# Performance work log

Measured on AMD Instinct MI355X. Metric: run time of the kernel, lower is better.

## Reference

```python
import math
import jax, jax.numpy as jnp
from jax import lax

D_MODEL = 1024
BATCH = 8
SEQ = 4096
DEPTH = 2

CTX_LEN = 256
GRID_W = 64
N_HEADS = 8
QK_NOPE = 64
QK_ROPE = 32
V_DIM = 64
Q_LORA = 256
KV_LORA = 256
ROPE_THETA = 10000.0
Q_BLOCK = 128
ATTN_SCALE = 1.0 / math.sqrt(QK_NOPE + QK_ROPE)
CONV_WIDTH = 512
CONV_K = 3
S5_WIDTH = 512
S5_GROUP = 16
S5_GROUPS = S5_WIDTH // S5_GROUP
S5_STATE = 64
DT_MIN = 1e-3
DT_MAX = 1e-1
N_BRANCH = 3
D_FF = 4 * D_MODEL
EPS = 1e-6
OFF_Q = 0
OFF_KV = OFF_Q + Q_LORA
OFF_PE = OFF_KV + KV_LORA
OFF_CB = OFF_PE + QK_ROPE
OFF_CC = OFF_CB + CONV_WIDTH
OFF_CX = OFF_CC + CONV_WIDTH
OFF_S5 = OFF_CX + CONV_WIDTH
OFF_G = OFF_S5 + S5_WIDTH
IN_COLS = OFF_G + N_BRANCH * D_MODEL


def rms_norm(x, g):
    xf = x.astype(jnp.float32)
    y = xf * lax.rsqrt(jnp.mean(xf * xf, axis=-1, keepdims=True) + EPS)
    return (y * g.astype(jnp.float32)).astype(x.dtype)


def modulate(x, shift, scale):
    return x * (1 + scale) + shift


def squared_relu_mlp(x, w1, w2):
    return jnp.square(jax.nn.relu(x @ w1)) @ w2


def axial_rope_tables(n_tokens, dtype):
    rows = n_tokens // GRID_W
    row = jnp.repeat(jnp.arange(rows), GRID_W)
    col = jnp.tile(jnp.arange(GRID_W), rows)
    pos = jnp.stack([row, col], axis=-1).astype(jnp.float32)
    n_freq = QK_ROPE // 4
    inv = ROPE_THETA ** (-jnp.arange(n_freq, dtype=jnp.float32) / n_freq)
    ang = pos[:, :, None, None] * inv[None, None, None, :]
    ang = jnp.broadcast_to(ang, (n_tokens, 2, 2, n_freq)).reshape(n_tokens, QK_ROPE)
    return jnp.cos(ang).astype(dtype), jnp.sin(ang).astype(dtype)


def apply_rope(x, cos, sin):
    xr = x.reshape(x.shape[:-1] + (2, 2, QK_ROPE // 4))
    rot = jnp.concatenate([-xr[..., 1:, :], xr[..., :1, :]], axis=-2).reshape(x.shape)
    return x * cos + rot * sin


def mla_queries(z_q, q_norm, w_uq, rope):
    b, n, _ = z_q.shape
    q = (rms_norm(z_q, q_norm) @ w_uq).reshape(b, n, N_HEADS, QK_NOPE + QK_ROPE).transpose(0, 2, 1, 3)
    q_nope, q_pe = q[..., :QK_NOPE], q[..., QK_NOPE:]
    if rope is not None:
        q_pe = apply_rope(q_pe, rope[0], rope[1])
    return jnp.concatenate([q_nope, q_pe], axis=-1)


def mla_keys_values(z_kv, z_pe, kv_norm, w_ukv, rope):
    b, n, _ = z_kv.shape
    kv = (rms_norm(z_kv, kv_norm) @ w_ukv).reshape(b, n, N_HEADS, QK_NOPE + V_DIM).transpose(0, 2, 1, 3)
    k_nope, v = kv[..., :QK_NOPE], kv[..., QK_NOPE:]
    k_pe = z_pe[:, None]
    if rope is not None:
        k_pe = apply_rope(k_pe, rope[0], rope[1])
    k = jnp.concatenate([k_nope, jnp.broadcast_to(k_pe, (b, N_HEADS, n, QK_ROPE))], axis=-1)
    return k, v


def softmax_attend(q, k, v):
    s = jnp.einsum('bhqd,bhkd->bhqk', q, k).astype(jnp.float32) * ATTN_SCALE
    p = jax.nn.softmax(s, axis=-1).astype(v.dtype)
    return jnp.einsum('bhqk,bhkd->bhqd', p, v)


def blocked_attend(q, k, v):
    b, h, n, dk = q.shape
    nb = n // Q_BLOCK
    qb = q.reshape(b, h, nb, Q_BLOCK, dk).transpose(2, 0, 1, 3, 4)
    ob = lax.map(lambda qi: softmax_attend(qi, k, v), qb)
    return ob.transpose(1, 2, 0, 3, 4).reshape(b, h, n, V_DIM)


def merge_heads(o):
    b, h, n, d = o.shape
    return o.transpose(0, 2, 1, 3).reshape(b, n, h * d)


def short_conv(z_b, z_c, z_x, conv_w, conv_w_out):
    u = z_c * z_x
    n = u.shape[1]
    pad = CONV_K // 2
    up = jnp.pad(u, ((0, 0), (pad, pad), (0, 0)))
    y = up[:, 0:n] * conv_w[0]
    for j in range(1, CONV_K):
        y = y + up[:, j:j + n] * conv_w[j]
    return (z_b * y) @ conv_w_out


def cmul(ar, ai, br, bi):
    return ar * br - ai * bi, ar * bi + ai * br


def s5_discretise(a_re, a_im, log_dt, b_re, b_im):
    dt = jnp.exp(log_dt.astype(jnp.float32))[:, None]
    a_re = a_re.astype(jnp.float32)
    a_im = a_im.astype(jnp.float32)
    mag = jnp.exp(dt * a_re)
    ab_re, ab_im = mag * jnp.cos(dt * a_im), mag * jnp.sin(dt * a_im)
    den = a_re * a_re + a_im * a_im
    nr, ni = ab_re - 1.0, ab_im
    f_re = (nr * a_re + ni * a_im) / den
    f_im = (ni * a_re - nr * a_im) / den
    bb_re, bb_im = cmul(f_re[..., None], f_im[..., None], b_re.astype(jnp.float32), b_im.astype(jnp.float32))
    return ab_re, ab_im, bb_re, bb_im


def diag_scan(ab_re, ab_im, b_re, b_im):
    n = b_re.shape[1]
    a_re = jnp.broadcast_to(ab_re, (1, n) + ab_re.shape)
    a_im = jnp.broadcast_to(ab_im, (1, n) + ab_im.shape)

    def combine(e1, e2):
        a1r, a1i, b1r, b1i = e1
        a2r, a2i, b2r, b2i = e2
        ar, ai = cmul(a2r, a2i, a1r, a1i)
        br, bi = cmul(a2r, a2i, b1r, b1i)
        return ar, ai, br + b2r, bi + b2i

    _, _, s_re, s_im = lax.associative_scan(combine, (a_re, a_im, b_re, b_im), axis=1)
    return s_re, s_im


def s5_direction(u_c, u_l, a_re, a_im, log_dt, b_re, b_im, c_re, c_im, reverse, need_ctx_out):
    ab_re, ab_im, bb_re, bb_im = s5_discretise(a_re, a_im, log_dt, b_re, b_im)
    c_re = c_re.astype(jnp.float32)
    c_im = c_im.astype(jnp.float32)

    def flip(t):
        return t[:, ::-1] if reverse else t

    def drive(u):
        return jnp.einsum('blgc,gpc->blgp', u, bb_re), jnp.einsum('blgc,gpc->blgp', u, bb_im)

    def readout(s_re, s_im):
        return jnp.einsum('gcp,blgp->blgc', c_re, s_re) - jnp.einsum('gcp,blgp->blgc', c_im, s_im)

    bc_re, bc_im = drive(flip(u_c))
    sc_re, sc_im = diag_scan(ab_re, ab_im, bc_re, bc_im)
    i_re, i_im = cmul(ab_re, ab_im, sc_re[:, -1], sc_im[:, -1])
    bl_re, bl_im = drive(flip(u_l))
    bl_re = bl_re.at[:, 0].add(i_re)
    bl_im = bl_im.at[:, 0].add(i_im)
    sl_re, sl_im = diag_scan(ab_re, ab_im, bl_re, bl_im)
    y_l = flip(readout(sl_re, sl_im))
    y_c = flip(readout(sc_re, sc_im)) if need_ctx_out else None
    return y_l, y_c


def s5_branch(u_c, u_l, a_re, a_im, log_dt, b_re, b_im, c_re, c_im, s5_d, w_glu, need_ctx_out):
    dtype = u_l.dtype

    def groups(u):
        return u.astype(jnp.float32).reshape(u.shape[0], u.shape[1], S5_GROUPS, S5_GROUP)

    gc, gl = groups(u_c), groups(u_l)
    d = s5_d.astype(jnp.float32).reshape(S5_GROUPS, S5_GROUP)
    y_l = d * gl
    y_c = d * gc if need_ctx_out else None
    for direction in range(2):
        yl_d, yc_d = s5_direction(gc, gl, a_re[direction], a_im[direction], log_dt[direction],
                                  b_re[direction], b_im[direction], c_re[direction], c_im[direction],
                                  direction == 1, need_ctx_out)
        y_l = y_l + yl_d
        if need_ctx_out:
            y_c = y_c + yc_d

    def glu(y):
        z = jax.nn.gelu(y.reshape(y.shape[0], y.shape[1], S5_WIDTH)).astype(dtype) @ w_glu
        return z[..., :D_MODEL] * jax.nn.sigmoid(z[..., D_MODEL:])

    return glu(y_l), (glu(y_c) if need_ctx_out else None)


def gated_merge(z_gate, y_att, y_conv, y_s5, w_out):
    b, n, _ = z_gate.shape
    g = jax.nn.sigmoid(z_gate).reshape(b, n, N_BRANCH, D_MODEL)
    return (g[:, :, 0] * y_att + g[:, :, 1] * y_conv + g[:, :, 2] * y_s5) @ w_out


def token_mixers(xn, hn, w_in, q_norm, w_uq, kv_norm, w_ukv, w_o, conv_w, conv_w_out,
                 a_re, a_im, log_dt, b_re, b_im, c_re, c_im, s5_d, w_glu, w_out, rope, need_ctx_out):
    zx = xn @ w_in
    if need_ctx_out:
        zh = hn @ w_in
        zh_kvpe, zh_s5 = zh[..., OFF_KV:OFF_CB], zh[..., OFF_S5:OFF_G]
    else:
        zh_kvpe = hn @ w_in[:, OFF_KV:OFF_CB]
        zh_s5 = hn @ w_in[:, OFF_S5:OFF_G]
    k_c, v_c = mla_keys_values(zh_kvpe[..., :KV_LORA], zh_kvpe[..., KV_LORA:], kv_norm, w_ukv, None)
    k_x, v_x = mla_keys_values(zx[..., OFF_KV:OFF_PE], zx[..., OFF_PE:OFF_CB], kv_norm, w_ukv, rope)
    q_x = mla_queries(zx[..., OFF_Q:OFF_KV], q_norm, w_uq, rope)
    k_all = jnp.concatenate([k_c, k_x], axis=2)
    v_all = jnp.concatenate([v_c, v_x], axis=2)
    att_x = merge_heads(blocked_attend(q_x, k_all, v_all)) @ w_o
    conv_x = short_conv(zx[..., OFF_CB:OFF_CC], zx[..., OFF_CC:OFF_CX], zx[..., OFF_CX:OFF_S5], conv_w, conv_w_out)
    s5_x, s5_h = s5_branch(zh_s5, zx[..., OFF_S5:OFF_G], a_re, a_im, log_dt, b_re, b_im, c_re, c_im,
                           s5_d, w_glu, need_ctx_out)
    y_x = gated_merge(zx[..., OFF_G:], att_x, conv_x, s5_x, w_out)
    if not need_ctx_out:
        return y_x, None
    q_h = mla_queries(zh[..., OFF_Q:OFF_KV], q_norm, w_uq, None)
    att_h = merge_heads(softmax_attend(q_h, k_c, v_c)) @ w_o
    conv_h = short_conv(zh[..., OFF_CB:OFF_CC], zh[..., OFF_CC:OFF_CX], zh[..., OFF_CX:OFF_S5], conv_w, conv_w_out)
    y_h = gated_merge(zh[..., OFF_G:], att_h, conv_h, s5_h, w_out)
    return y_x, y_h


def setup_inputs(seed: int = 0) -> dict:
    key = jax.random.key(seed)
    ks = jax.random.split(key, 32)
    f32 = jnp.float32

    def nrm(k, shape, scale):
        return jax.random.normal(k, shape, f32) * scale

    def gain(k, shape):
        return 1.0 + 0.02 * jax.random.normal(k, shape, f32)

    n_idx = jnp.arange(S5_STATE, dtype=f32)
    s5_a_re = -0.5 + 0.01 * jax.random.normal(ks[14], (DEPTH, 2, S5_GROUPS, S5_STATE), f32)
    s5_a_im = math.pi * n_idx + 0.01 * jax.random.normal(ks[15], (DEPTH, 2, S5_GROUPS, S5_STATE), f32)
    s5_log_dt = jax.random.uniform(ks[16], (DEPTH, 2, S5_GROUPS), f32, math.log(DT_MIN), math.log(DT_MAX))
    return {
        'x': nrm(ks[0], (BATCH, SEQ, D_MODEL), 1.0),
        'c': nrm(ks[1], (BATCH, D_MODEL), 1.0),
        'ctx': nrm(ks[2], (BATCH, CTX_LEN, D_MODEL), 1.0),
        'c_ctx': nrm(ks[3], (D_MODEL,), 1.0),
# ... rest of the reference not shown
```

## Files before the change

kernel.hip:

```cpp
#include <hip/hip_runtime.h>
#include <hip/hip_cooperative_groups.h>
#include <stdint.h>
#include <cstdio>
namespace cg = cooperative_groups;

typedef unsigned short bf16_t;
typedef short bf16x8 __attribute__((ext_vector_type(8)));
typedef float f32x4 __attribute__((ext_vector_type(4)));
typedef unsigned u32x4 __attribute__((ext_vector_type(4)));
typedef unsigned u32x2 __attribute__((ext_vector_type(2)));
#define DEV __device__ __forceinline__

constexpr int MLAT = 32768, MCTX = 2048, MALL = 34816;
constexpr int LDZ = 2816, ZQ = 0, ZKV = 256, ZCB = 512, ZCC = 1024, ZCX = 1536, ZS5 = 2048, ZPE = 2560;
constexpr int ZCV = 0, ZAO = 512, ZS5A = 1024, ZMG = 1536;
constexpr int NKEY = 4352;
constexpr int NCH = 1088;
constexpr float EPSN = 1e-6f;

constexpr size_t OFF_MOD  = 0;
constexpr size_t OFF_ROPE = OFF_MOD + 2ull * 9 * 6144 * 4;
constexpr size_t OFF_KTAB = OFF_ROPE + 4096;
constexpr size_t OFF_XC   = OFF_KTAB + 32ull * 2 * 32 * 256 * 4;
constexpr size_t OFF_S    = OFF_XC + 2048ull * 1024 * 4;
// ... 493 lines not shown
  it -= 128;
  if (it < 128) { cvt_tile(p.conv_w_out + (size_t)l * 512 * 1024, 512, 1024, (bf16_t*)(ws + OFF_WC), 0, nullptr, it / 8, it % 8, smem); return; }
  it -= 128;
  if (it < 256) { cvt_tile(p.w_glu + (size_t)l * 512 * 2048, 512, 2048, (bf16_t*)(ws + OFF_WGLU), 0, nullptr, it / 8, it % 8, smem); return; }
  it -= 256;
  if (it < 256) { cvt_tile(p.w_out + (size_t)l * 1024 * 1024, 1024, 1024, (bf16_t*)(ws + OFF_WOUT), 0, nullptr, it / 16, it % 16, smem); return; }
  it -= 256;
  if (it < 1024) { cvt_tile(p.w1 + (size_t)l * 1024 * 4096, 1024, 4096, (bf16_t*)(ws + OFF_W1), 0, nullptr, it / 16, it % 16, smem); return; }
  it -= 1024;
  cvt_tile(p.w2 + (size_t)l * 4096 * 1024, 4096, 1024, (bf16_t*)(ws + OFF_W2), 0, nullptr, it / 64, it % 64, smem);
}
constexpr int N_CVT = 4400;

struct Disc { double dt; float are, aim, fre, fim; };
DEV Disc s5_disc(const P& p, int l, int dir, int g, int pp) {
  Disc d; const int gi = (l * 2 + dir) * 32 + g;
  d.dt = (double)expf(p.log_dt[gi]); d.are = p.a_re[gi * 64 + pp]; d.aim = p.a_im[gi * 64 + pp];
  const float mag = __expf((float)(d.dt * (double)d.are)); float sn, cs; sincos_d(d.dt * (double)d.aim, sn, cs);
  const float abr = mag * cs, abi = mag * sn, den = d.are * d.are + d.aim * d.aim, nr = abr - 1.0f, ni = abi;
  d.fre = (nr * d.are + ni * d.aim) / den; d.fim = (ni * d.are - nr * d.aim) / den;
  return d;
}
DEV float2 cpow(const Disc& d, int e) {
  const float mag = __expf((float)((double)e * d.dt * (double)d.are)); float sn, cs; sincos_d((double)e * d.dt * (double)d.aim, sn, cs);
  return make_float2(mag * cs, mag * sn);
}
DEV float2 cmulf(float2 a, float2 b) { return make_float2(a.x * b.x - a.y * b.y, a.x * b.y + a.y * b.x); }

DEV void ktab_item(const P& p, int l, int it, char* smem) {
  const int tid = get_tid();
  const int lb = it & 7, dir = (it >> 3) & 1, g = it >> 4, gi = (l * 2 + dir) * 32 + g;
  smem += vboff();
  float2* CW = (float2*)smem;
  float2* BB = (float2*)(smem + 32768);
  float2* WL = (float2*)(smem + 40960);
  float2* FL = (float2*)(smem + 43008);
  {
    const int li = tid >> 6, pp = tid & 63;
    const Disc d = s5_disc(p, l, dir, g, pp);
    WL[tid] = cpow(d, lb * 4 + li);
    if (li == 0) FL[pp] = make_float2(d.fre, d.fim);
  }
  __syncthreads();
  for (int e = tid; e < 4096; e += 256) {
    const int li = e >> 10, co = (e >> 6) & 15, pp = e & 63;
    const float2 c = make_float2(p.c_re[((size_t)gi * 16 + co) * 64 + pp], p.c_im[((size_t)gi * 16 + co) * 64 + pp]);
    CW[e] = cmulf(c, WL[li * 64 + pp]);
  }
  for (int e = tid; e < 1024; e += 256) {
    const int pp = e >> 4;
    const float2 b = make_float2(p.b_re[(size_t)gi * 1024 + e], p.b_im[(size_t)gi * 1024 + e]);
    BB[e] = cmulf(FL[pp], b);
  }
  __syncthreads();
  float* ktab = (float*)(p.ws + OFF_KTAB);
  const int co = tid >> 4, ci = tid & 15;
#pragma unroll
  for (int li = 0; li < 4; ++li) {
    float acc = 0.f;
    for (int pp = 0; pp < 64; ++pp) { const float2 cw = CW[(li * 16 + co) * 64 + pp], bb = BB[pp * 16 + ci]; acc += cw.x * bb.x - cw.y * bb.y; }
    ktab[(((size_t)g * 2 + dir) * 32 + lb * 4 + li) * 256 + co * 16 + ci] = acc;
  }
  __syncthreads();
}
DEV void ef_item(const P& p, int l, int it) {
  const int g = it >> 4, id = (it & 15) * 256 + get_tid();
  const int t = id & 31, pp = (id >> 5) & 63, dir = id >> 11, gi = (l * 2 + dir) * 32 + g;
  const Disc d = s5_disc(p, l, dir, g, pp);
  const float2 we = cpow(d, dir == 0 ? t + 1 : 32 - t), wf = cpow(d, dir == 0 ? 31 - t : t);
  unsigned* Et = (unsigned*)(p.ws + OFF_ET) + (size_t)g * 512 * 128;
  bf16_t* Ft = (bf16_t*)(p.ws + OFF_FT) + (size_t)g * 256 * 512;
#pragma unroll
  for (int c = 0; c < 16; ++c) {
    const float2 cc = make_float2(p.c_re[((size_t)gi * 16 + c) * 64 + pp], p.c_im[((size_t)gi * 16 + c) * 64 + pp]);
    const float2 cw = cmulf(cc, we);
    Et[(size_t)(t * 16 + c) * 128 + dir * 64 + pp] = pk_bf16(cw.x, -cw.y);
  }
  const float2 f = make_float2(d.fre, d.fim);
  unsigned fr[8], fi[8];
#pragma unroll
  for (int c2 = 0; c2 < 8; ++c2) {
    const size_t bi = ((size_t)gi * 64 + pp) * 16 + c2 * 2;
    const float2 v0 = cmulf(wf, cmulf(f, make_float2(p.b_re[bi], p.b_im[bi])));
    const float2 v1 = cmulf(wf, cmulf(f, make_float2(p.b_re[bi + 1], p.b_im[bi + 1])));
    fr[c2] = pk_bf16(v0.x, v1.x); fi[c2] = pk_bf16(v0.y, v1.y);
  }
  u32x4* r0 = (u32x4*)(Ft + (size_t)(dir * 128 + pp * 2) * 512 + t * 16);
  u32x4* r1 = (u32x4*)(Ft + (size_t)(dir * 128 + pp * 2 + 1) * 512 + t * 16);
  r0[0] = (u32x4){fr[0], fr[1], fr[2], fr[3]}; r0[1] = (u32x4){fr[4], fr[5], fr[6], fr[7]};
  r1[0] = (u32x4){fi[0], fi[1], fi[2], fi[3]}; r1[1] = (u32x4){fi[4], fi[5], fi[6], fi[7]};
}
DEV void mt_item(const P& p, int l, int it) {
  const int g = it >> 7, id = (it & 127) * 256 + get_tid();
  const int k8 = id & 63, n = id >> 6, ti = k8 >> 1, ci0 = (k8 & 1) * 8, to = n >> 4, co = n & 15;
  const float* ktab = (const float*)(p.ws + OFF_KTAB);
  float v[8];
  if (to != ti) {
    const int dir = to > ti ? 0 : 1, lag = to > ti ? to - ti : ti - to;
    const f32x4* s = (const f32x4*)(ktab + (((size_t)g * 2 + dir) * 32 + lag) * 256 + co * 16 + ci0);
    const f32x4 a = s[0], b = s[1];
    v[0] = a[0]; v[1] = a[1]; v[2] = a[2]; v[3] = a[3]; v[4] = b[0]; v[5] = b[1]; v[6] = b[2]; v[7] = b[3];
  } else {
    const f32x4* s0 = (const f32x4*)(ktab + (((size_t)g * 2 + 0) * 32) * 256 + co * 16 + ci0);
    const f32x4* s1 = (const f32x4*)(ktab + (((size_t)g * 2 + 1) * 32) * 256 + co * 16 + ci0);
    const f32x4 a = s0[0] + s1[0], b = s0[1] + s1[1];
    v[0] = a[0]; v[1] = a[1]; v[2] = a[2]; v[3] = a[3]; v[4] = b[0]; v[5] = b[1]; v[6] = b[2]; v[7] = b[3];
    const float dd = p.s5_d[l * 512 + g * 16 + co];
#pragma unroll
    for (int e = 0; e < 8; ++e) if (ci0 + e == co) v[e] += dd;
  }
  u32x4 w; w.x = pk_bf16(v[0], v[1]); w.y = pk_bf16(v[2], v[3]); w.z = pk_bf16(v[4], v[5]); w.w = pk_bf16(v[6], v[7]);
  *(u32x4*)((bf16_t*)(p.ws + OFF_MT) + ((size_t)g * 512 + n) * 512 + k8 * 8) = w;
}

DEV void norm_rows(const P& p, const float* lat, const float* ctxp, int nrows, const float* gain, const float* modl, int ishift, int iscale) {
  const int lane = get_tid() & 63, wid = get_tid() >> 6;
  bf16_t* XN = (bf16_t*)(p.ws + OFF_XN);
  for (int item = vbid(); item < nrows / 8; item += vgrid()) {
    const int row0 = item * 8 + wid * 2;
    f32x4 v[2][4]; float ss[2];
#pragma unroll
    for (int q = 0; q < 2; ++q) {
      const int row = row0 + q;
      const float* src = row < MLAT ? lat + (size_t)row * 1024 : ctxp + (size_t)(row - MLAT) * 1024;
#pragma unroll
      for (int i = 0; i < 4; ++i) v[q][i] = ((const f32x4*)src)[lane + 64 * i];
    }
#pragma unroll
    for (int q = 0; q < 2; ++q) {
      float s = 0.f;
#pragma unroll
      for (int i = 0; i < 4; ++i) s += v[q][i][0] * v[q][i][0] + v[q][i][1] * v[q][i][1] + v[q][i][2] * v[q][i][2] + v[q][i][3] * v[q][i][3];
      ss[q] = wave_sum(s);
    }
#pragma unroll
    for (int q = 0; q < 2; ++q) {
      const int row = row0 + q, bi = row < MLAT ? row >> 12 : 8;
      const float rstd = rsqrtf(ss[q] * (1.0f / 1024.0f) + EPSN);
      const float* msh = modl + ((size_t)bi * 6 + ishift) * 1024; const float* msc = modl + ((size_t)bi * 6 + iscale) * 1024;
#pragma unroll
      for (int i = 0; i < 4; ++i) {
        const int col = (lane + 64 * i) * 4;
        const f32x4 g = *(const f32x4*)(gain + col), sh = *(const f32x4*)(msh + col), sc = *(const f32x4*)(msc + col);
        const f32x4 y = v[q][i] * rstd * g * (sc + 1.0f) + sh;
        *(u32x2*)(XN + (size_t)row * 1024 + col) = (u32x2){pk_bf16(y[0], y[1]), pk_bf16(y[2], y[3])};
      }
    }
  }
}
DEV void ph_final(const P& p) {
  const int lane = get_tid() & 63, wid = get_tid() >> 6;
  for (int item = vbid(); item < MLAT / 8; item += vgrid()) {
    const int row0 = item * 8 + wid * 2;
    f32x4 v[2][4]; float ss[2];
#pragma unroll
    for (int q = 0; q < 2; ++q)
#pragma unroll
      for (int i = 0; i < 4; ++i) v[q][i] = ((const f32x4*)(p.out + (size_t)(row0 + q) * 1024))[lane + 64 * i];
#pragma unroll
    for (int q = 0; q < 2; ++q) {
      float s = 0.f;
#pragma unroll
      for (int i = 0; i < 4; ++i) s += v[q][i][0] * v[q][i][0] + v[q][i][1] * v[q][i][1] + v[q][i][2] * v[q][i][2] + v[q][i][3] * v[q][i][3];
      ss[q] = wave_sum(s);
    }
#pragma unroll
    for (int q = 0; q < 2; ++q) {
      const float rstd = rsqrtf(ss[q] * (1.0f / 1024.0f) + EPSN);
#pragma unroll
      for (int i = 0; i < 4; ++i) { const int col = (lane + 64 * i) * 4; const f32x4 g = *(const f32x4*)(p.norm_final + col); ((f32x4*)(p.out + (size_t)(row0 + q) * 1024))[lane + 64 * i] = v[q][i] * rstd * g; }
    }
  }
}

DEV void ph_prep(const P& p, int l, char* smem) {
  for (int r_ = 0, nr_ = rounds_of(N_CVT); r_ < nr_; ++r_) { int it = vbid() + r_ * vgrid(); it = it < N_CVT ? it : N_CVT - 1; cvt_item(p, l, it, smem); }
  for (int r_ = 0, nr_ = rounds_of(512); r_ < nr_; ++r_) { int it = vbid() + r_ * vgrid(); it = it < 512 ? it : 511; ktab_item(p, l, it, smem); }
  for (int it = vbid(); it < 512; it += vgrid()) ef_item(p, l, it);
  { float* ssq = (float*)(p.ws + OFF_SSQ); const int step = vgrid() * 256; int i = vbid() * 256 + get_tid();
#pragma unroll
    for (int e = 0; e < 4; ++e) { if (i < MALL * 2) ssq[i] = 0.f; i += step; } }
  const float* modl = (const float*)(p.ws + OFF_MOD) + (size_t)l * 9 * 6144;
  if (l == 0) norm_rows(p, p.x, p.ctx, MALL, p.norm_mix, modl, 0, 1);
  else norm_rows(p, p.out, (const float*)(p.ws + OFF_XC), MALL, p.norm_mix + 1024, modl, 0, 1);
}

DEV void ph_in(const P& p, int l, char* smem) {
  for (int it = vbid(); it < 4096; it += vgrid()) mt_item(p, l, it);
}

DEV void rms_rows(const bf16_t* zb, int row0, int rmax, float* srstd) {
  const int tid = get_tid(), r = tid >> 1, half = tid & 1;
  int row = row0 + r; row = row < rmax ? row : rmax - 1;
  const u32x4* q = (const u32x4*)(zb + (size_t)row * LDZ + half * 128);
  float ss = 0.f;
#pragma unroll 4
  for (int i = 0; i < 16; ++i) {
    const u32x4 w = q[i];
    ss += bflo(w.x) * bflo(w.x) + bfhi(w.x) * bfhi(w.x) + bflo(w.y) * bflo(w.y) + bfhi(w.y) * bfhi(w.y) + bflo(w.z) * bflo(w.z) + bfhi(w.z) * bfhi(w.z) + bflo(w.w) * bflo(w.w) + bfhi(w.w) * bfhi(w.w);
  }
  ss += __shfl_xor(ss, 1);
  if (!half) srstd[r] = rsqrtf(ss * (1.0f / 256.0f) + EPSN);
  __syncthreads();
}

DEV void ph_mid(const P& p, int l, bool need, char* smem) {
  const int tid = get_tid(), lane = tid & 63, wid = tid >> 6, wm = wid >> 1, wn = wid & 1, l15 = lane & 15, lq = lane >> 4;
  bf16_t* Z = (bf16_t*)(p.ws + OFF_Z);
  bf16_t* Qb = (bf16_t*)(p.ws + OFF_Q); bf16_t* Kb = (bf16_t*)(p.ws + OFF_K); bf16_t* Vt = (bf16_t*)(p.ws + OFF_VT);
  float* srstd = (float*)(smem + 65536) + (vboff() >> 2);
  const float2* rope = (const float2*)(p.ws + OFF_ROPE);
  for (int it = vbid(); it < MALL / 16; it += vgrid()) {
    const int row = it * 16 + (tid >> 4), e = tid & 15, a = e >> 3, f = e & 7;
    const bf16_t* zp = Z + (size_t)row * LDZ + ZPE + a * 16 + f;
    float x0 = __uint_as_float((unsigned)zp[0] << 16), x1 = __uint_as_float((unsigned)zp[8] << 16);
    int b, key;
    if (row < MLAT) {
      b = row >> 12; const int n = row & 4095; key = 256 + n;
      const float2 cs = rope[(a ? (n & 63) : (n >> 6)) * 8 + f];
      const float t0 = x0 * cs.x - x1 * cs.y, t1 = x1 * cs.x + x0 * cs.y; x0 = t0; x1 = t1;
    } else { const int cr = row - MLAT; b = cr >> 8; key = cr & 255; }
    const unsigned w = pk_bf16(x0, x1);
#pragma unroll
    for (int h = 0; h < 8; ++h) *(unsigned*)(Kb + ((size_t)(b * 8 + h) * NKEY + key) * 96 + 64 + a * 16 + f * 2) = w;
  }
}

DEV void ph_carry(const P& p, int l, bool need) {
  const int tid = get_tid();
  bf16_t* Z = (bf16_t*)(p.ws + OFF_Z);
  for (int it = vbid(); it < 128; it += vgrid()) {
    const int idx = it * 256 + tid, pp = idx & 63, dir = (idx >> 6) & 1, g = (idx >> 7) & 31, b = idx >> 12;
    const Disc d = s5_disc(p, l, dir, g, pp);
    const float2 at = cpow(d, 32);
    unsigned* S = (unsigned*)(p.ws + OFF_S) + (g * 256 + dir * 128 + pp * 2) / 2;
    float sr = 0.f, si = 0.f;
    for (int blk = 0; blk < 17; ++blk) {
      unsigned v[8]; int rows[8];
#pragma unroll
      for (int e = 0; e < 8; ++e) {
        int r;
        if (blk == 0) r = 1024 + b * 8 + (dir ? 7 - e : e);
        else { const int j = (blk - 1) * 8 + e; r = b * 128 + (dir ? 127 - j : j); }
        rows[e] = r; v[e] = S[(size_t)r * 4096];
      }
#pragma unroll
      for (int e = 0; e < 8; ++e) {
        S[(size_t)rows[e] * 4096] = pk_bf16(sr, si);
        const float nr = at.x * sr - at.y * si + bflo(v[e]), ni = at.x * si + at.y * sr + bfhi(v[e]);
        sr = nr; si = ni;
      }
    }
  }
  {
    const int Mc = need ? MALL : MLAT;
    const int ch = (tid & 63) * 8, rsub = tid >> 6;
    const float* cw = p.conv_w + (size_t)l * 3 * 512 + ch;
    float w0[8], w1[8], w2[8];
#pragma unroll
    for (int e = 0; e < 8; ++e) { w0[e] = cw[e]; w1[e] = cw[512 + e]; w2[e] = cw[1024 + e]; }
    for (int it = vbid(); it < Mc / 32; it += vgrid()) {
      const int rbase = it * 32 + rsub * 8;
      float up[8], uc[8], un[8];
      auto loadu = [&](int row, bool valid, float (&u)[8]) {
        if (valid) {
          const u32x4 c = *(const u32x4*)(Z + (size_t)row * LDZ + ZCC + ch), x = *(const u32x4*)(Z + (size_t)row * LDZ + ZCX + ch);
          u[0] = bflo(c.x) * bflo(x.x); u[1] = bfhi(c.x) * bfhi(x.x); u[2] = bflo(c.y) * bflo(x.y); u[3] = bfhi(c.y) * bfhi(x.y);
          u[4] = bflo(c.z) * bflo(x.z); u[5] = bfhi(c.z) * bfhi(x.z); u[6] = bflo(c.w) * bflo(x.w); u[7] = bfhi(c.w) * bfhi(x.w);
        } else {
#pragma unroll
          for (int e = 0; e < 8; ++e) u[e] = 0.f;
        }
      };
      auto tpos = [&](int row, int& t, int& len) { if (row < MLAT) { t = row & 4095; len = 4096; } else { t = (row - MLAT) & 255; len = 256; } };
      int t0, len0; tpos(rbase, t0, len0);
      loadu(rbase - 1, t0 > 0, up); loadu(rbase, true, uc);
#pragma unroll
      for (int rr = 0; rr < 8; ++rr) {
        const int row = rbase + rr; int t, len; tpos(row, t, len);
        loadu(row + 1, t < len - 1, un);
        const u32x4 zb = *(const u32x4*)(Z + (size_t)row * LDZ + ZCB + ch);
        float y[8];
#pragma unroll
        for (int e = 0; e < 8; ++e) y[e] = w0[e] * up[e] + w1[e] * uc[e] + w2[e] * un[e];
        u32x4 o;
        o.x = pk_bf16(bflo(zb.x) * y[0], bfhi(zb.x) * y[1]); o.y = pk_bf16(bflo(zb.y) * y[2], bfhi(zb.y) * y[3]);
        o.z = pk_bf16(bflo(zb.z) * y[4], bfhi(zb.z) * y[5]); o.w = pk_bf16(bflo(zb.w) * y[6], bfhi(zb.w) * y[7]);
        *(u32x4*)(Z + (size_t)row * LDZ + ZCV + ch) = o;
#pragma unroll
        for (int e = 0; e < 8; ++e) { up[e] = uc[e]; uc[e] = un[e]; }
      }
    }
  }
}

DEV float max3a(float a, float b, float c) { float r; asm("v_max3_f32 %0, %1, %2, %3" : "=v"(r) : "v"(a), "v"(b), "v"(c)); return r; }
DEV void attn_item(const P& p, int bh, int qrow0, int nkt, int outrow0, char* smem) {
  int tid; asm volatile("v_mov_b32 %0, %1" : "=v"(tid) : "v"((int)threadIdx.x));
  const int lane = tid & 63, wid = __builtin_amdgcn_readfirstlane(tid >> 6), l15 = lane & 15, lq = lane >> 4;
  const bf16_t* Qb = (const bf16_t*)(p.ws + OFF_Q) + (size_t)bh * NKEY * 96;
  const bf16_t* Kb = (const bf16_t*)(p.ws + OFF_K) + (size_t)bh * NKEY * 96;
  const bf16_t* Vt = (const bf16_t*)(p.ws + OFF_VT) + (size_t)bh * 64 * NKEY;
  bf16_t* Z = (bf16_t*)(p.ws + OFF_Z);
  constexpr int KB = 16384, VB = 8192, VBASE = 3 * KB;
  int vo = 0; asm volatile("" : "+v"(vo));
  bf16x8 qf[2][3];
#pragma unroll
  for (int qt = 0; qt < 2; ++qt)
#pragma unroll
    for (int ks = 0; ks < 3; ++ks) qf[qt][ks] = *(const bf16x8*)(Qb + (size_t)(qrow0 + wid * 32 + qt * 16 + l15) * 96 + ks * 32 + lq * 8);
  f32x4 o[4][2];
#pragma unroll
  for (int vt = 0; vt < 4; ++vt)
#pragma unroll
    for (int qt = 0; qt < 2; ++qt) o[vt][qt] = (f32x4){0.f, 0.f, 0.f, 0.f};
  float mused[2] = {0.f, 0.f};
  f32x4 osum[2] = {(f32x4){0.f, 0.f, 0.f, 0.f}, (f32x4){0.f, 0.f, 0.f, 0.f}};
  const bf16x8 ones = __builtin_bit_cast(bf16x8, (u32x4){0x3f803f80u, 0x3f803f80u, 0x3f803f80u, 0x3f803f80u});
  u32x4 kr[2], vr[1];
  const int krow = tid >> 4, kc = tid & 15;
  const int vrow = tid >> 3, vc = tid & 7;
  const int kwo = vo + krow * 256 + ((kc ^ (krow & 15)) << 4), vwo = vo + VBASE + vrow * 128 + ((vc ^ ((vrow >> 1) & 7)) << 4);
  const int kro = vo + l15 * 256, vro = vo + VBASE + l15 * 128;
  f32x4 st[4][2];
  bf16x8 pf[2][2], vf[2][4];
#define ALOAD(kt) { const int key0_ = (kt) * 64; \
    if (kc < 12) { _Pragma("unroll") for (int i = 0; i < 2; ++i) kr[i] = *(const u32x4*)(Kb + (size_t)(key0_ + krow + 32 * i) * 96 + kc * 8); } \
    vr[0] = *(const u32x4*)(Vt + (size_t)vrow * NKEY + key0_ + vc * 8); }
#define ASTORE(slot) { char* sk_ = smem + (slot) * KB; char* sv_ = smem + (slot) * VB; \
    if (kc < 12) { _Pragma("unroll") for (int i = 0; i < 2; ++i) *(u32x4*)(sk_ + kwo + i * 8192) = kr[i]; } \
    *(u32x4*)(sv_ + vwo) = vr[0]; }
#define LDK(dst, s_, ks_) { _Pragma("unroll") for (int kk = 0; kk < 4; ++kk) dst[kk] = *(const bf16x8*)((s_) + kk * 4096 + kro + ((((ks_) * 4 + lq) ^ l15) << 4)); }
#define MMK(src_, ks_) { _Pragma("unroll") for (int kk = 0; kk < 4; ++kk) _Pragma("unroll") for (int qt = 0; qt < 2; ++qt) st[kk][qt] = __builtin_amdgcn_mfma_f32_16x16x32_bf16(src_[kk], qf[qt][ks_], st[kk][qt], 0, 0, 0); }
#define QK(slot) { const char* s = smem + (slot) * KB; bf16x8 kfa[4], kfb[4]; \
    LDK(kfa, s, 0); LDK(kfb, s, 1); \
    _Pragma("unroll") for (int kk = 0; kk < 4; ++kk) _Pragma("unroll") for (int qt = 0; qt < 2; ++qt) { const float nm = -mused[qt]; st[kk][qt] = (f32x4){nm, nm, nm, nm}; } \
    __builtin_amdgcn_s_setprio(1); MMK(kfa, 0); LDK(kfa, s, 2); MMK(kfb, 1); MMK(kfa, 2); __builtin_amdgcn_s_setprio(0); }
#define SM(first) { _Pragma("unroll") for (int qt = 0; qt < 2; ++qt) { \
      float mx = max3a(st[0][qt][0], st[0][qt][1], st[0][qt][2]); \
      mx = max3a(mx, st[0][qt][3], st[1][qt][0]); mx = max3a(mx, st[1][qt][1], st[1][qt][2]); mx = max3a(mx, st[1][qt][3], st[2][qt][0]); \
      mx = max3a(mx, st[2][qt][1], st[2][qt][2]); mx = max3a(mx, st[2][qt][3], st[3][qt][0]); mx = max3a(mx, st[3][qt][1], st[3][qt][2]); mx = max3a(mx, st[3][qt][3], st[3][qt][3]); \
      if ((first) || __builtin_amdgcn_ballot_w64(mx > 8.0f) != 0) {     \
        mx = fmaxf(mx, __shfl_xor(mx, 16)); mx = fmaxf(mx, __shfl_xor(mx, 32)); \
        const float sc = __builtin_amdgcn_exp2f(-mx); \
        mused[qt] += mx; \
        _Pragma("unroll") for (int vt = 0; vt < 4; ++vt) o[vt][qt] = o[vt][qt] * sc; \
        osum[qt] = osum[qt] * sc; \
        _Pragma("unroll") for (int kk = 0; kk < 4; ++kk) _Pragma("unroll") for (int r = 0; r < 4; ++r) st[kk][qt][r] = __builtin_amdgcn_exp2f(st[kk][qt][r] - mx); \
      } else { \
        _Pragma("unroll") for (int kk = 0; kk < 4; ++kk) _Pragma("unroll") for (int r = 0; r < 4; ++r) st[kk][qt][r] = __builtin_amdgcn_exp2f(st[kk][qt][r]); \
      } \
      _Pragma("unroll") for (int k2 = 0; k2 < 2; ++k2) { \
        u32x4 w; \
        w.x = pk_bf16(st[2 * k2][qt][0], st[2 * k2][qt][1]); w.y = pk_bf16(st[2 * k2][qt][2], st[2 * k2][qt][3]); \
        w.z = pk_bf16(st[2 * k2 + 1][qt][0], st[2 * k2 + 1][qt][1]); w.w = pk_bf16(st[2 * k2 + 1][qt][2], st[2 * k2 + 1][qt][3]); \
        pf[qt][k2] = __builtin_bit_cast(bf16x8, w); } } }
#define PVLOAD(slot) { const char* s = smem + (slot) * VB; \
    _Pragma("unroll") for (int vt = 0; vt < 4; ++vt) vf[0][vt] = *(const bf16x8*)(s + vt * 2048 + vro + (((0 * 4 + lq) ^ (l15 >> 1)) << 4)); }
#define PVMMA(slot) { const char* s = smem + (slot) * VB; \
    _Pragma("unroll") for (int vt = 0; vt < 4; ++vt) vf[1][vt] = *(const bf16x8*)(s + vt * 2048 + vro + (((1 * 4 + lq) ^ (l15 >> 1)) << 4)); \
    __builtin_amdgcn_s_setprio(1); \
    _Pragma("unroll") for (int k2 = 0; k2 < 2; ++k2) _Pragma("unroll") for (int vt = 0; vt < 4; ++vt) \
      _Pragma("unroll") for (int qt = 0; qt < 2; ++qt) o[vt][qt] = __builtin_amdgcn_mfma_f32_16x16x32_bf16(vf[k2][vt], pf[qt][k2], o[vt][qt], 0, 0, 0); \
    _Pragma("unroll") for (int k2 = 0; k2 < 2; ++k2) _Pragma("unroll") for (int qt = 0; qt < 2; ++qt) osum[qt] = __builtin_amdgcn_mfma_f32_16x16x32_bf16(ones, pf[qt][k2], osum[qt], 0, 0, 0); \
    __builtin_amdgcn_s_setprio(0); }
  const bool skew = vbsel() != 0;
  asm volatile("" : "+s"(nkt));
#define ABAR() { asm volatile("s_waitcnt lgkmcnt(0)" ::: "memory"); __builtin_amdgcn_s_barrier(); asm volatile("" ::: "memory"); }
  ALOAD(0); ASTORE(0); if (nkt > 1) ALOAD(1); ABAR();
  int cur = 0, prev = 2, nxt = 1;
#pragma nounroll
  for (int kt = 0; kt < nkt; ++kt) {
    if (kt + 1 < nkt) ASTORE(nxt);
    if (kt + 2 < nkt) ALOAD(kt + 2);
    if (!skew) { QK(cur); PVLOAD(cur); __builtin_amdgcn_sched_barrier(0); SM(kt == 0); PVMMA(cur); }
    else { if (kt > 0) { PVLOAD(prev); __builtin_amdgcn_sched_barrier(0); SM(kt == 1); PVMMA(prev); } QK(cur); }
    ABAR();
    prev = cur; cur = nxt; nxt = (nxt == 2) ? 0 : nxt + 1;
  }
  if (skew) { PVLOAD(prev); SM(nkt == 1); PVMMA(prev); }
  ABAR();
#undef ABAR
#undef ALOAD
#undef ASTORE
#undef QK
#undef SM
#undef PVLOAD
#undef PVMMA
#undef LDK
#undef MMK
  const int h = bh & 7;
#pragma unroll
  for (int qt = 0; qt < 2; ++qt) {
    const float inv = 1.0f / osum[qt][0];
    const int row = outrow0 + wid * 32 + qt * 16 + l15;
#pragma unroll
    for (int vt = 0; vt < 4; ++vt) {
      const f32x4 v = o[vt][qt] * inv;
      *(u32x2*)(Z + (size_t)row * LDZ + ZAO + h * 64 + vt * 16 + lq * 4) = (u32x2){pk_bf16(v[0], v[1]), pk_bf16(v[2], v[3])};
    }
  }
}

DEV float gelu_t(float x) { const float z = 0.7978845608028654f * (x + 0.044715f * x * x * x); const float e = __expf(2.0f * z); return 0.5f * x * (2.0f - 2.0f / (1.0f + e)); }

DEV void ph_attn(const P& p, int l, bool need, char* smem) {
  const int tid = get_tid(), lane = tid & 63, wid = tid >> 6, wm = wid >> 1, wn = wid & 1, l15 = lane & 15, lq = lane >> 4;
  bf16_t* Z = (bf16_t*)(p.ws + OFF_Z);
  {
    const bf16_t* Mt = (const bf16_t*)(p.ws + OFF_MT); const bf16_t* Et = (const bf16_t*)(p.ws + OFF_ET); const bf16_t* S = (const bf16_t*)(p.ws + OFF_S);
    const int nmt = need ? 9 : 8, rmax = need ? NCH : 1024;
    for (int r_ = 0, nr_ = rounds_of(32 * nmt * 4); r_ < nr_; ++r_) { int t = vbid() + r_ * vgrid(); t = t < (32 * nmt * 4) ? t : (32 * nmt * 4) - 1;
      const int g = t / (nmt * 4), mt = (t % (nmt * 4)) >> 2, nt = t & 3;
      f32x4 acc[4][4]; zero_acc<4>(acc);
      ASrc a; a.p = Z + ZS5 + g * 16; a.lda = 32 * LDZ; a.row0 = mt * 128; a.rmax = rmax; a.segshift = 4; a.segstride = LDZ;
      gemm_core<4, true>(acc, a, Mt + ((size_t)g * 512 + nt * 128) * 512, 512, 512, smem);
      gemm_core<4, true>(acc, asrc(S + g * 256, 8192, mt * 128, rmax), Et + ((size_t)g * 512 + nt * 128) * 256, 256, 256, smem);
#pragma unroll
      for (int i = 0; i < 4; ++i) {
        const int crow = mt * 128 + wm * 64 + i * 16 + l15;
        if (crow < rmax) {
#pragma unroll
          for (int j = 0; j < 4; ++j) {
            const int n = nt * 128 + wn * 64 + j * 16 + lq * 4, tt = n >> 4, c = n & 15;
            *(u32x2*)(Z + (size_t)(crow * 32 + tt) * LDZ + ZS5A + g * 16 + c) =
                (u32x2){pk_bf16(gelu_t(acc[i][j][0]), gelu_t(acc[i][j][1])), pk_bf16(gelu_t(acc[i][j][2]), gelu_t(acc[i][j][3]))};
          }
        }
      }
    }
  }
  for (int it = blockIdx.x; it < 1024; it += gridDim.x) {
    const int r = it >> 8, w = it & 255, xcd = w & 7, slot = w >> 3;
    const int bh = r * 16 + xcd * 2 + (slot >> 4), qb = slot & 15;
    attn_item(p, bh, qb * 256, 68, (bh >> 3) * 4096 + qb * 256, smem);
  }
  if (need) for (int it = blockIdx.x; it < 64; it += gridDim.x) attn_item(p, it, 4096, 4, MLAT + (it >> 3) * 256, smem);
}

DEV int n_jobs(int ph) { return ph == 2 ? 1 : ph == 3 ? 3 : ph == 6 ? 7 : (ph == 7 || ph == 9 || ph == 10) ? 1 : 0; }
DEV pg8::Job get_job(KP kp, int ph, int l, int j) {
  const P p = ldp(kp);
  const bool need = (l == 0); const int M = need ? MALL : MLAT;
  char* ws = p.ws;
  const bf16_t* Z = (const bf16_t*)(ws + OFF_Z); const bf16_t* XN = (const bf16_t*)(ws + OFF_XN);
  const bf16_t* Wg = (const bf16_t*)(ws + OFF_WIN) + (size_t)LDZ * 1024;
  bf16_t* T = (bf16_t*)(ws + OFF_T); bf16_t* MG = (bf16_t*)(ws + OFF_MG);
  float* xc = (float*)(ws + OFF_XC);
  pg8::Job b; b.lda = 1024; b.M = M; b.N = 1024; b.K = 1024; b.mode = 0; b.O = T; b.ldc = 1024; b.T = T; b.slat = p.out; b.sctx = xc; b.dlat = p.out; b.dctx = xc;
  b.modg = (const float*)(ws + OFF_MOD) + (size_t)l * 9 * 6144; b.A = XN; b.Bt = Wg;
  b.segstride = 0; b.pnstrideA = 0; b.rows = M; b.ssq = nullptr; b.O2 = nullptr;
  if (ph == 2) { b.M = MALL; b.rows = MALL; b.N = LDZ; b.Bt = (const bf16_t*)(ws + OFF_WIN); b.O = (bf16_t*)(ws + OFF_Z); b.ldc = LDZ; b.ssq = (float*)(ws + OFF_SSQ); }
  else if (ph == 3) {
    b.ssq = (float*)(ws + OFF_SSQ); b.K = 256; b.lda = LDZ; b.modg = (const float*)(ws + OFF_ROPE);
    if (j == 0) { b.A = Z + ZQ; b.Bt = (const bf16_t*)(ws + OFF_WUQ); b.N = 768; b.mode = 6; b.O = (bf16_t*)(ws + OFF_Q); }
    else if (j == 1) { b.A = Z + ZKV; b.Bt = (const bf16_t*)(ws + OFF_WUKV); b.M = MALL; b.rows = MALL; b.N = 1024; b.mode = 7; b.O = (bf16_t*)(ws + OFF_K); b.O2 = (bf16_t*)(ws + OFF_VT); }
    else { b.ssq = nullptr; b.A = Z + ZS5; b.lda = 32 * LDZ; b.segstride = LDZ; b.pnstrideA = 16; b.Bt = (const bf16_t*)(ws + OFF_FT); b.M = 1280; b.rows = NCH; b.N = 8192; b.K = 512; b.mode = 0; b.O = (bf16_t*)(ws + OFF_S); b.ldc = 8192; }
  }
  else if (ph == 6) {
    if (j == 0) { b.A = Z + ZAO; b.lda = LDZ; b.Bt = (const bf16_t*)(ws + OFF_WO); b.K = 512; }
    else if (j == 1) { b.mode = 2; b.O = MG; }
    else if (j == 2) { b.A = Z + ZCV; b.lda = LDZ; b.Bt = (const bf16_t*)(ws + OFF_WC); b.K = 512; }
    else if (j == 3) { b.mode = 3; b.O = MG; b.Bt = Wg + (size_t)1024 * 1024; }
    else if (j == 4) { b.A = Z + ZS5A; b.lda = LDZ; b.Bt = (const bf16_t*)(ws + OFF_WGLU); b.K = 512; }
    else if (j == 5) { b.A = Z + ZS5A; b.lda = LDZ; b.Bt = (const bf16_t*)(ws + OFF_WGLU) + (size_t)1024 * 512; b.K = 512; b.mode = 1; }
    else { b.mode = 3; b.O = MG; b.Bt = Wg + (size_t)2048 * 1024; }
  } else if (ph == 7) {
    b.A = MG; b.Bt = (const bf16_t*)(ws + OFF_WOUT); b.mode = 5; b.modg += 2 * 1024;
    if (l == 0) { b.slat = p.x; b.sctx = p.ctx; }
  } else if (ph == 9) { b.Bt = (const bf16_t*)(ws + OFF_W1); b.N = 4096; b.mode = 4; b.O = (bf16_t*)(ws + OFF_Z); b.ldc = 4096; }
  else { b.A = Z; b.lda = 4096; b.K = 4096; b.Bt = (const bf16_t*)(ws + OFF_W2); b.mode = 5; b.modg += 5 * 1024; }
  return b;
}

#define LAS __attribute__((address_space(3)))
#define XB_TMO      128
#define XB_XCNT(j)  (256  + 64 * (j))
#define XB_XSUB(j)  (1280 + 64 * (j))
#define XB_XGEN(j)  (2304 + 64 * (j))
#define XB_TOP      3328
#define XB_TOPGEN   3392
#define XCD_BAR_WORDS 3456
#define XB_SPIN_CAP (1u << 18)

__device__ __forceinline__ unsigned xb_ld(unsigned* p)              { return __hip_atomic_load(p, __ATOMIC_RELAXED, __HIP_MEMORY_SCOPE_AGENT); }
__device__ __forceinline__ unsigned xb_add(unsigned* p, unsigned v) { return __hip_atomic_fetch_add(p, v, __ATOMIC_RELAXED, __HIP_MEMORY_SCOPE_AGENT); }
__device__ __forceinline__ unsigned xb_xcc_id() { return (unsigned)__builtin_amdgcn_s_getreg((3 << 11) | 20) & 0xFu; }
#define XB_SPIN(cond, bar) do { unsigned _sp = 0; while (cond) { __builtin_amdgcn_s_sleep(1); \
    if ((++_sp & 255u) == 0u) { if (xb_ld(&(bar)[XB_TMO])) break; if (_sp > XB_SPIN_CAP) { atomicAdd(&(bar)[XB_TMO], 1u); break; } } } } while (0)

struct XcdBarrier {
    unsigned* bar; unsigned x;
    volatile LAS unsigned* st;
};

__device__ __forceinline__ XcdBarrier xcd_barrier_post(unsigned* bar, volatile LAS unsigned* st) {
    XcdBarrier b; b.bar = bar; b.x = xb_xcc_id(); b.st = st;
    if (threadIdx.x == 0) (void)xb_add(&bar[XB_XCNT(b.x)], 1u);
    return b;
}
__device__ __forceinline__ void xcd_barrier_complete(unsigned* bar, unsigned x, unsigned& nloc, unsigned& nx) {
    const unsigned G = gridDim.x * gridDim.y * gridDim.z;
    unsigned sum, cnt, mine, sp = 0u;
    for (;;) {
        sum = 0u; cnt = 0u; mine = 0u;
#pragma unroll
        for (unsigned j = 0; j < 16; ++j) { const unsigned c = xb_ld(&bar[XB_XCNT(j)]); sum += c; cnt += (c > 0u) ? 1u : 0u; mine = (j == x) ? c : mine; }
        if (sum == G) break;
        __builtin_amdgcn_s_sleep(1);
        if ((++sp & 255u) == 0u) { if (xb_ld(&bar[XB_TMO])) break; if (sp > XB_SPIN_CAP) { atomicAdd(&bar[XB_TMO], 1u); break; } }
    }
    nloc = mine > 0u ? mine : 1u; nx = cnt > 0u ? cnt : 1u;
}

__device__ __forceinline__ void xcd_barrier(const XcdBarrier& b) {
    asm volatile("s_waitcnt vmcnt(0)" ::: "memory");
    __syncthreads();
    if (threadIdx.x == 0) {
        unsigned* bar = b.bar;
        __builtin_amdgcn_s_waitcnt(0);
        unsigned nloc = b.st[0], nx = b.st[1];
        if (nloc == 0u) { xcd_barrier_complete(bar, b.x, nloc, nx); b.st[0] = nloc; b.st[1] = nx; }
        const unsigned old = xb_add(&bar[XB_XSUB(b.x)], 1u);
        const unsigned gen = old / nloc;
        if (old + 1u == (gen + 1u) * nloc) {
            __builtin_amdgcn_fence(__ATOMIC_RELEASE, "agent");
            asm volatile("s_waitcnt vmcnt(0)" ::: "memory");
            const unsigned og = xb_add(&bar[XB_TOP], 1u);
            const unsigned tg = og / nx;
            if (og + 1u == (tg + 1u) * nx) xb_add(&bar[XB_TOPGEN], 1u);
            else XB_SPIN(xb_ld(&bar[XB_TOPGEN]) == tg, bar);
            __builtin_amdgcn_fence(__ATOMIC_ACQUIRE, "agent");
            xb_add(&bar[XB_XGEN(b.x)], 1u);
            asm volatile("s_waitcnt vmcnt(0)" ::: "memory");
        } else {
            XB_SPIN(xb_ld(&bar[XB_XGEN(b.x)]) == gen, bar);
            __builtin_amdgcn_fence(__ATOMIC_ACQUIRE, "agent");
            asm volatile("s_waitcnt vmcnt(0)" ::: "memory");
        }
    }
    __syncthreads();
}

DEV void run_phase(KP kp, int ph, int l, char* smem) {
  const bool need = (l == 0);
  switch (ph) {
    case 0: { const P p = ldp(kp); ph_ada(p, smem); } break;
    case 1: { const P p = ldp(kp); ph_prep(p, l, smem); } break;
    case 2: { const P p = ldp(kp); ph_in(p, l, smem); } break;
    case 3: { const P p = ldp(kp); ph_mid(p, l, need, smem); } break;
    case 4: { const P p = ldp(kp); ph_carry(p, l, need); } break;
    case 5: { const P p = ldp(kp); ph_attn(p, l, need, smem); } break;
    case 8: { const P p = ldp(kp); norm_rows(p, p.out, (const float*)(p.ws + OFF_XC), need ? MALL : MLAT, p.norm_mlp + l * 1024, (const float*)(p.ws + OFF_MOD) + (size_t)l * 9 * 6144, 3, 4); } break;
    case 11: { const P p = ldp(kp); ph_final(p); } break;
    default: break;
  }
}

__global__ void __launch_bounds__(512) mega(P p_unused) {
  __shared__ __attribute__((aligned(16))) char smem_all[163840];
  char* smem = smem_all;
  KP kp = (KP)__builtin_amdgcn_kernarg_segment_ptr();
  cg::grid_group grid = cg::this_grid();
  unsigned* xb_st = (unsigned*)(smem_all + 163824);
  if (threadIdx.x == 0) { xb_st[0] = 0u; xb_st[1] = 0u; }
  __syncthreads();
  unsigned* barw; { const P p0 = ldp(kp); barw = (unsigned*)(p0.ws + OFF_BAR); }
  const XcdBarrier XB = xcd_barrier_post(barw, (volatile LAS unsigned*)xb_st);
  run_phase(kp, 0, 0, smem);
  grid.sync();
  for (int l = 0; l < 2; ++l)
    for (int ph = 1; ph <= 10; ++ph) {
      for (int rep_ = 0; rep_ < 1 + DUPN(ph); ++rep_) {
        const int nj = n_jobs(ph);
        if (nj == 0 || ph == 2 || ph == 3) run_phase(kp, ph, l, smem);
        for (int j = 0; j < nj; ++j) { const pg8::Job jb = get_job(kp, ph, l, j); run_job(smem, jb); }
        xcd_barrier(XB);
      }
    }
  run_phase(kp, 11, 0, smem);
}

extern "C" void kernel_launch(void* const* d_in, const int* in_sizes, int n_in, void* d_out, int out_size, void* d_ws, size_t ws_size, hipStream_t stream) {
  static int grid_blocks = 0;
  if (!grid_blocks) {
    int dev = 0, cus = 0, per_cu = 0;
    hipGetDevice(&dev);
    hipDeviceGetAttribute(&cus, hipDeviceAttributeMultiprocessorCount, dev);
    hipOccupancyMaxActiveBlocksPerMultiprocessor(&per_cu, mega, 512, 0);
    if (per_cu > 1) per_cu = 1;
    grid_blocks = cus * per_cu;
  }
  if (ws_size < WS_TOTAL) fprintf(stderr, "workspace too small: %zu < %zu\n", ws_size, (size_t)WS_TOTAL);
  (void)hipMemsetAsync((char*)d_ws + OFF_BAR, 0, BAR_BYTES, stream);
  P p{};
  const float** f = (const float**)&p;
  for (int i = 0; i < 29; ++i) f[i] = (const float*)d_in[i];
  p.out = (float*)d_out; p.ws = (char*)d_ws;
  void* args[] = {&p};
  hipError_t e = hipLaunchCooperativeKernel((void*)mega, dim3(grid_blocks), dim3(512), args, 0, stream);
  if (e != hipSuccess) fprintf(stderr, "cooperative launch failed: %s (grid %d)\n", hipGetErrorString(e), grid_blocks);
}
```

Before: 4.877 ms.

## Process attention keys in pairs of 64-key tiles per barrier with six LDS slots

```diff
diff --git a/kernel.hip b/kernel.hip
--- a/kernel.hip
+++ b/kernel.hip
@@ -819,7 +819,7 @@
   const bf16_t* Kb = (const bf16_t*)(p.ws + OFF_K) + (size_t)bh * NKEY * 96;
   const bf16_t* Vt = (const bf16_t*)(p.ws + OFF_VT) + (size_t)bh * 64 * NKEY;
   bf16_t* Z = (bf16_t*)(p.ws + OFF_Z);
-  constexpr int KB = 16384, VB = 8192, VBASE = 3 * KB;
+  constexpr int KB = 16384, VB = 8192, VBASE = 6 * KB;
   int vo = 0; asm volatile("" : "+v"(vo));
   bf16x8 qf[2][3];
 #pragma unroll
@@ -834,19 +834,19 @@
   float mused[2] = {0.f, 0.f};
   f32x4 osum[2] = {(f32x4){0.f, 0.f, 0.f, 0.f}, (f32x4){0.f, 0.f, 0.f, 0.f}};
   const bf16x8 ones = __builtin_bit_cast(bf16x8, (u32x4){0x3f803f80u, 0x3f803f80u, 0x3f803f80u, 0x3f803f80u});
-  u32x4 kr[2], vr[1];
+  u32x4 kr[4], vr[2];
   const int krow = tid >> 4, kc = tid & 15;
   const int vrow = tid >> 3, vc = tid & 7;
   const int kwo = vo + krow * 256 + ((kc ^ (krow & 15)) << 4), vwo = vo + VBASE + vrow * 128 + ((vc ^ ((vrow >> 1) & 7)) << 4);
   const int kro = vo + l15 * 256, vro = vo + VBASE + l15 * 128;
   f32x4 st[4][2];
   bf16x8 pf[2][2], vf[2][4];
-#define ALOAD(kt) { const int key0_ = (kt) * 64; \
-    if (kc < 12) { _Pragma("unroll") for (int i = 0; i < 2; ++i) kr[i] = *(const u32x4*)(Kb + (size_t)(key0_ + krow + 32 * i) * 96 + kc * 8); } \
-    vr[0] = *(const u32x4*)(Vt + (size_t)vrow * NKEY + key0_ + vc * 8); }
+#define ALOAD(kt) { const int key0_ = (kt) * 128; \
+    if (kc < 12) { _Pragma("unroll") for (int i = 0; i < 4; ++i) kr[i] = *(const u32x4*)(Kb + (size_t)(key0_ + krow + 32 * i) * 96 + kc * 8); } \
+    _Pragma("unroll") for (int i = 0; i < 2; ++i) vr[i] = *(const u32x4*)(Vt + (size_t)vrow * NKEY + key0_ + i * 64 + vc * 8); }
 #define ASTORE(slot) { char* sk_ = smem + (slot) * KB; char* sv_ = smem + (slot) * VB; \
-    if (kc < 12) { _Pragma("unroll") for (int i = 0; i < 2; ++i) *(u32x4*)(sk_ + kwo + i * 8192) = kr[i]; } \
-    *(u32x4*)(sv_ + vwo) = vr[0]; }
+    if (kc < 12) { _Pragma("unroll") for (int i = 0; i < 4; ++i) *(u32x4*)(sk_ + kwo + i * 8192) = kr[i]; } \
+    _Pragma("unroll") for (int i = 0; i < 2; ++i) *(u32x4*)(sv_ + vwo + i * VB) = vr[i]; }
 #define LDK(dst, s_, ks_) { _Pragma("unroll") for (int kk = 0; kk < 4; ++kk) dst[kk] = *(const bf16x8*)((s_) + kk * 4096 + kro + ((((ks_) * 4 + lq) ^ l15) << 4)); }
 #define MMK(src_, ks_) { _Pragma("unroll") for (int kk = 0; kk < 4; ++kk) _Pragma("unroll") for (int qt = 0; qt < 2; ++qt) st[kk][qt] = __builtin_amdgcn_mfma_f32_16x16x32_bf16(src_[kk], qf[qt][ks_], st[kk][qt], 0, 0, 0); }
 #define QK(slot) { const char* s = smem + (slot) * KB; bf16x8 kfa[4], kfb[4]; \
@@ -884,18 +884,27 @@
   const bool skew = vbsel() != 0;
   asm volatile("" : "+s"(nkt));
 #define ABAR() { asm volatile("s_waitcnt lgkmcnt(0)" ::: "memory"); __builtin_amdgcn_s_barrier(); asm volatile("" ::: "memory"); }
-  ALOAD(0); ASTORE(0); if (nkt > 1) ALOAD(1); ABAR();
-  int cur = 0, prev = 2, nxt = 1;
+  const int npair = nkt >> 1;
+  ALOAD(0); ASTORE(0); if (npair > 1) ALOAD(1); ABAR();
+  int s0 = 0;
 #pragma nounroll
-  for (int kt = 0; kt < nkt; ++kt) {
-    if (kt + 1 < nkt) ASTORE(nxt);
-    if (kt + 2 < nkt) ALOAD(kt + 2);
-    if (!skew) { QK(cur); PVLOAD(cur); __builtin_amdgcn_sched_barrier(0); SM(kt == 0); PVMMA(cur); }
-    else { if (kt > 0) { PVLOAD(prev); __builtin_amdgcn_sched_barrier(0); SM(kt == 1); PVMMA(prev); } QK(cur); }
+  for (int kp = 0; kp < npair; ++kp) {
+    const int sn = (s0 == 4) ? 0 : s0 + 2;
+    if (kp + 1 < npair) ASTORE(sn);
+    if (kp + 2 < npair) ALOAD(kp + 2);
+    if (!skew) {
+      QK(s0); PVLOAD(s0); __builtin_amdgcn_sched_barrier(0); SM(kp == 0); PVMMA(s0);
+      QK(s0 + 1); PVLOAD(s0 + 1); __builtin_amdgcn_sched_barrier(0); SM(false); PVMMA(s0 + 1);
+    } else {
+      if (kp > 0) { const int sp = (s0 == 0) ? 5 : s0 - 1; PVLOAD(sp); __builtin_amdgcn_sched_barrier(0); SM(false); PVMMA(sp); }
+      QK(s0);
+      PVLOAD(s0); __builtin_amdgcn_sched_barrier(0); SM(kp == 0); PVMMA(s0);
+      QK(s0 + 1);
+    }
     ABAR();
-    prev = cur; cur = nxt; nxt = (nxt == 2) ? 0 : nxt + 1;
-  }
-  if (skew) { PVLOAD(prev); SM(nkt == 1); PVMMA(prev); }
+    s0 = sn;
+  }
+  if (skew) { const int sp = (s0 == 0) ? 5 : s0 - 1; PVLOAD(sp); SM(false); PVMMA(sp); }
   ABAR();
 #undef ABAR
 #undef ALOAD
```

Result: no change. 4.811 ms (-1.4%).
